# Performance work log

Hardware: AMD Instinct MI355X
Metric: run time of the kernel (lower is better)

The kernel has to match this reference:

```python
import jax, jax.numpy as jnp
from jax import lax
import numpy as np

D_MODEL = 1024
BATCH = 32
SEQ = 2048
DEPTH = 2
DEC_BATCH = 16
DEC_SEQ = 32
PAST_LEN = 4096

CHUNK = 64
PLE_DIM = 256
MLA_HEADS = 8
NOPE_DIM = 64
ROPE_DIM = 32
V_DIM = 64
Q_LORA = 384
KV_LORA = 256
ROPE_THETA = 10000.0
Q_BLOCK = 128
ATTN_SCALE = (NOPE_DIM + ROPE_DIM) ** -0.5
HG_HEADS = 4
HG_DK = 128
HG_DV = 128
HG_FDIM = HG_HEADS * HG_DK
HG_IDIM = HG_HEADS * HG_DV
HG_BLOCK = 16
N_GROUPS = 4
EXPERTS_PER_GROUP = 8
N_EXPERTS = N_GROUPS * EXPERTS_PER_GROUP
TOP_K = 2
D_EXPERT = 512
MOE_BLOCK = 128
DN_ALPHA = (2 * DEPTH) ** 0.25
DN_BETA = (8 * DEPTH) ** -0.25
EPS = 1e-6
SPLITS = (Q_LORA, KV_LORA, ROPE_DIM, HG_FDIM, HG_FDIM, HG_IDIM, HG_IDIM, D_MODEL, D_MODEL)
D_IN = Q_LORA + KV_LORA + ROPE_DIM + 2 * HG_FDIM + 2 * HG_IDIM + 2 * D_MODEL


def layernorm(x, g, b):
    xf = x.astype(jnp.float32)
    mu = xf.mean(-1, keepdims=True)
    var = jnp.square(xf - mu).mean(-1, keepdims=True)
    return ((xf - mu) * lax.rsqrt(var + EPS)).astype(x.dtype) * g + b


def rmsnorm(x, g):
    xf = x.astype(jnp.float32)
    return (xf * lax.rsqrt(jnp.square(xf).mean(-1, keepdims=True) + EPS)).astype(x.dtype) * g


def rope(x, pos):
    half = ROPE_DIM // 2
    inv = ROPE_THETA ** (-jnp.arange(half, dtype=jnp.float32) / half)
    ang = pos.astype(jnp.float32)[:, None] * inv[None, :]
    shape = (1, x.shape[1]) + (1,) * (x.ndim - 3) + (half,)
    c, s = jnp.cos(ang).reshape(shape), jnp.sin(ang).reshape(shape)
    xf = x.astype(jnp.float32)
    x1, x2 = xf[..., :half], xf[..., half:]
    return jnp.concatenate([x1 * c - x2 * s, x2 * c + x1 * s], axis=-1).astype(x.dtype)


def mla_prompt_attention(q_nope, q_rope, ckv, k_rope, w_uk, w_uv):
    B, S = ckv.shape[:2]
    k_nope = jnp.einsum('bsc,chn->bshn', ckv, w_uk)
    v = jnp.einsum('bsc,chv->bshv', ckv, w_uv)
    nqb = S // Q_BLOCK
    key_chunk = jnp.arange(S) // CHUNK

    def block(args):
        qn, qr, j = args
        s = jnp.einsum('bqhn,bkhn->bhqk', qn, k_nope) + jnp.einsum('bqhr,bkr->bhqk', qr, k_rope)
        s = s.astype(jnp.float32) * ATTN_SCALE
        q_chunk = (j * Q_BLOCK + jnp.arange(Q_BLOCK)) // CHUNK
        mask = key_chunk[None, :] <= q_chunk[:, None]
        p = jax.nn.softmax(jnp.where(mask, s, -jnp.inf), axis=-1).astype(v.dtype)
        return jnp.einsum('bhqk,bkhv->bqhv', p, v)

    qn_b = q_nope.reshape(B, nqb, Q_BLOCK, MLA_HEADS, NOPE_DIM).swapaxes(0, 1)
    qr_b = q_rope.reshape(B, nqb, Q_BLOCK, MLA_HEADS, ROPE_DIM).swapaxes(0, 1)
    out = lax.map(block, (qn_b, qr_b, jnp.arange(nqb)))
    return out.swapaxes(0, 1).reshape(B, S, MLA_HEADS * V_DIM)


def mla_sample_attention(q_nope, q_rope, ckv_all, krope_all, w_uk, w_uv):
    B, L = q_nope.shape[:2]
    q_lat = jnp.einsum('bqhn,chn->bqhc', q_nope, w_uk)
    s = jnp.einsum('bqhc,bkc->bhqk', q_lat, ckv_all) + jnp.einsum('bqhr,bkr->bhqk', q_rope, krope_all)
    p = jax.nn.softmax(s.astype(jnp.float32) * ATTN_SCALE, axis=-1).astype(ckv_all.dtype)
    lat = jnp.einsum('bhqk,bkc->bqhc', p, ckv_all)
    out = jnp.einsum('bqhc,chv->bqhv', lat, w_uv)
    return out.reshape(B, L, MLA_HEADS * V_DIM)


def hgrn2_lower_bounds(hg_lb):
    c = jnp.cumsum(jax.nn.softmax(hg_lb.astype(jnp.float32), axis=0), axis=0)
    return c - c[0:1]


def hgrn2_features(f_pre, q_pre, i_pre, lb):
    B, L, _ = f_pre.shape
    z = f_pre.astype(jnp.float32).reshape(B, L, HG_HEADS, HG_DK)
    lb = lb.reshape(HG_HEADS, HG_DK)
    log_f = jnp.logaddexp(jnp.log(lb), jnp.log1p(-lb) + jax.nn.log_sigmoid(z))
    k = (1.0 - lb) * jax.nn.sigmoid(-z)
    q = jax.nn.silu(q_pre.astype(jnp.float32)).reshape(B, L, HG_HEADS, HG_DK)
    v = i_pre.astype(jnp.float32).reshape(B, L, HG_HEADS, HG_DV)
    return q, k, v, log_f


def hgrn2_block(q, k, v, log_f, S0):
    L = q.shape[1]
    b = jnp.cumsum(log_f, axis=1)
    inter = jnp.einsum('blhk,bhkv->blhv', q * jnp.exp(b), S0)
    diff = b[:, :, None] - b[:, None, :]
    causal = (jnp.arange(L)[:, None] >= jnp.arange(L)[None, :])[None, :, :, None, None]
    decay = jnp.exp(jnp.where(causal, diff, -jnp.inf))
    A = jnp.einsum('bthk,btshk,bshk->bhts', q, decay, k)
    o = inter + jnp.einsum('bhts,bshv->bthv', A, v)
    b_end = b[:, -1]
    S = jnp.exp(b_end)[..., None] * S0 + jnp.einsum('bshk,bshv->bhkv', k * jnp.exp(b_end[:, None] - b), v)
    return o, S


def hgrn2_prompt(q, k, v, log_f):
    B, L = q.shape[:2]
    nb = L // HG_BLOCK

    def to_blocks(t):
        return t.reshape((B, nb, HG_BLOCK) + t.shape[2:]).swapaxes(0, 1)

    def step(S, blk):
        qb, kb, vb, fb = blk
        o, S = hgrn2_block(qb, kb, vb, fb, S)
        return S, o

    S0 = jnp.zeros((B, HG_HEADS, HG_DK, HG_DV), jnp.float32)
    S, o = lax.scan(step, S0, (to_blocks(q), to_blocks(k), to_blocks(v), to_blocks(log_f)))
    return o.swapaxes(0, 1).reshape(B, L, HG_HEADS, HG_DV), S


def moe_dispatch(xt, eidx, wts, w1, w3, w2):
    T, D = xt.shape
    A = T * TOP_K
    flat_e = eidx.reshape(A).astype(jnp.int32)
    flat_tok = jnp.repeat(jnp.arange(T, dtype=jnp.int32), TOP_K)
    flat_w = wts.reshape(A)
    order = jnp.argsort(flat_e)
    se, stok, sw = flat_e[order], flat_tok[order], flat_w[order]
    counts = jnp.zeros((N_EXPERTS,), jnp.int32).at[flat_e].add(1)
    start = jnp.cumsum(counts) - counts
    padded = (counts + MOE_BLOCK - 1) // MOE_BLOCK * MOE_BLOCK
    pend = jnp.cumsum(padded)
    pstart = pend - padded
    pos = pstart[se] + jnp.arange(A, dtype=jnp.int32) - start[se]
    n_blk = (A + N_EXPERTS * (MOE_BLOCK - 1) + MOE_BLOCK - 1) // MOE_BLOCK
    buf = jnp.zeros((n_blk * MOE_BLOCK, D), xt.dtype).at[pos].set(xt[stok])
    blk_e = jnp.searchsorted(pend, jnp.arange(n_blk, dtype=jnp.int32) * MOE_BLOCK, side='right')
    blk_e = jnp.minimum(blk_e, N_EXPERTS - 1)

    def expert_block(args):
        xb, e = args
        h = jax.nn.silu(xb @ w1[e]) * (xb @ w3[e])
        return h @ w2[e]

    out = lax.map(expert_block, (buf.reshape(n_blk, MOE_BLOCK, D), blk_e)).reshape(n_blk * MOE_BLOCK, D)
    return jnp.zeros((T, D), xt.dtype).at[stok].add(out[pos] * sw[:, None].astype(xt.dtype))


def hier_moe(x, w_rg, w_re, w1, w3, w2):
    B, L, D = x.shape
    xt = x.reshape(B * L, D)
    T = B * L
    g_prob = jax.nn.softmax((xt @ w_rg).astype(jnp.float32), axis=-1)
    g_top, g_idx = lax.top_k(g_prob, 1)
    e_logits = (xt @ w_re).astype(jnp.float32).reshape(T, N_GROUPS, EXPERTS_PER_GROUP)
    e_logits = jnp.take_along_axis(e_logits, g_idx[:, :, None], axis=1)[:, 0]
    e_top, e_idx = lax.top_k(jax.nn.softmax(e_logits, axis=-1), TOP_K)
    e_top = e_top / e_top.sum(-1, keepdims=True)
    wts = g_top * e_top
    eidx = g_idx * EXPERTS_PER_GROUP + e_idx
    return moe_dispatch(xt, eidx, wts, w1, w3, w2).reshape(B, L, D)


def trunk_layer(x, ple, pos, lp, lb, cache):
    B, L, _ = x.shape
    proj = x @ lp['w_in']
    cq, ckv, kr, f_pre, q_pre, i_pre, g_pre, ga, gb = jnp.split(proj, np.cumsum(SPLITS)[:-1].tolist(), axis=-1)
    q = (rmsnorm(cq, lp['q_norm']) @ lp['w_uq']).reshape(B, L, MLA_HEADS, NOPE_DIM + ROPE_DIM)
    q_nope, q_rope = q[..., :NOPE_DIM], rope(q[..., NOPE_DIM:], pos)
    ckv = rmsnorm(ckv, lp['kv_norm'])
    kr = rope(kr, pos)
    hq, hk, hv, hlogf = hgrn2_features(f_pre, q_pre, i_pre, lb)
    if cache is None:
        a = mla_prompt_attention(q_nope, q_rope, ckv, kr, lp['w_uk'], lp['w_uv'])
        o, S = hgrn2_prompt(hq, hk, hv, hlogf)
    else:
        ckv_all = jnp.concatenate([cache[0], ckv], axis=1)
        kr_all = jnp.concatenate([cache[1], kr], axis=1)
        a = mla_sample_attention(q_nope, q_rope, ckv_all, kr_all, lp['w_uk'], lp['w_uv'])
        o, S = hgrn2_block(hq, hk, hv, hlogf, cache[2].astype(jnp.float32))
    o = o * lax.rsqrt(jnp.square(o).mean(-1, keepdims=True) + EPS) * lp['hg_norm'].reshape(HG_HEADS, HG_DV).astype(jnp.float32)
    o = o * jax.nn.silu(g_pre.astype(jnp.float32)).reshape(B, L, HG_HEADS, HG_DV)
    o = o.reshape(B, L, HG_IDIM).astype(x.dtype)
    merged = jax.nn.sigmoid(ga) * (a @ lp['w_br_a']) + jax.nn.sigmoid(gb) * (o @ lp['w_br_b'])
    x = layernorm(DN_ALPHA * x + merged @ lp['w_out'], lp['ln1_g'], lp['ln1_b'])
    moe_out = hier_moe(x, lp['w_rg'], lp['w_re'], lp['w1'], lp['w3'], lp['w2'])
    ple_term = jax.nn.sigmoid(x @ lp['w_ple_gate']) * (ple @ lp['w_ple'])
    x = layernorm(DN_ALPHA * x + moe_out + ple_term, lp['ln2_g'], lp['ln2_b'])
    return x, ckv, kr, S.astype(x.dtype)


def setup_inputs(seed: int = 0) -> dict:
    key = jax.random.key(seed)
    ks = jax.random.split(key, 40)

    def nrm(k, shape, scale):
        return jax.random.normal(k, shape, jnp.float32) * scale

    col_scale = jnp.concatenate([
        jnp.ones((Q_LORA + KV_LORA + ROPE_DIM + 2 * HG_FDIM,), jnp.float32),
        jnp.full((HG_IDIM,), DN_BETA, jnp.float32),
        jnp.ones((HG_IDIM + 2 * D_MODEL,), jnp.float32)])
    return {
        'x_prompt': nrm(ks[0], (BATCH, SEQ, D_MODEL), 1.0),
# ... rest of the reference not shown
```

## Files before the change

### kernel.hip

```cpp
#include <hip/hip_runtime.h>
#include <hip/hip_cooperative_groups.h>
#include <stdint.h>
#include <stdio.h>
namespace cg = cooperative_groups;

#define DEVI __device__ __forceinline__
typedef unsigned short bf16_t;
typedef short bf16x8 __attribute__((ext_vector_type(8)));
typedef float f32x4 __attribute__((ext_vector_type(4)));
typedef float f32x16 __attribute__((ext_vector_type(16)));

constexpr int NTOK = 66048, TP = 65536, TS = 512;
constexpr int NCH = NTOK / 32;
constexpr int KPAD = 4160;
constexpr float DN_ALPHA = 1.4142135623730951f;
constexpr float EPS = 1e-6f;
constexpr float QSCALE = 0.10206207261596575f * 1.4426950408889634f;

constexpr size_t OUT_Y = 0;
constexpr size_t OUT_CKV_P = 67633152ull;
constexpr size_t OUT_KR_P = 101187584ull;
constexpr size_t OUT_ST_P = 105381888ull;
constexpr size_t OUT_CKV_S = 109576192ull;
constexpr size_t OUT_KR_S = 109838336ull;
constexpr size_t OUT_ST_S = 109871104ull;

constexpr size_t WO_IN = 0, WO_G = WO_IN + 2816ull * 1024, WO_UQ = WO_G + 2048ull * 1024, WO_KV = WO_UQ + 768ull * 384,
                 WO_BRA = WO_KV + 1024ull * 256, WO_BRB = WO_BRA + 1024ull * 512, WO_OUT = WO_BRB + 1024ull * 512,
                 WO_PG = WO_OUT + 1024ull * 1024, WO_PLE = WO_PG + 1024ull * 1024, WO_END = WO_PLE + 1024ull * 256;
static_assert(WO_END == 8945664ull, "small weights");

constexpr size_t al(size_t x) { return (x + 255) & ~size_t(255); }
constexpr size_t SZ_XB = (size_t)(NTOK + 1) * 1024 * 2, SZ_LIST = 32ull * NTOK * 4, SZ_KRS = 2ull * 16 * KPAD * 32 * 2,
                 SZ_G = (size_t)NTOK * 512 * 2, SZ_CQ = (size_t)NTOK * 384 * 2, SZ_CKR = (size_t)NTOK * 288 * 4,
                 SZ_FQ = (size_t)NTOK * 1024 * 2, SZ_CKVN = (size_t)NTOK * 256 * 2, SZ_KRB = (size_t)NTOK * 32 * 2,
                 SZ_QB = (size_t)NTOK * 768 * 2, SZ_AM = (size_t)NCH * 4 * 32 * 32 * 2, SZ_EB = (size_t)NCH * 4 * 128 * 4,
                 SZ_VT = 32ull * 8 * 64 * 2048 * 2, SZ_KNS = 16ull * KPAD * 512 * 2, SZ_VTS = 16ull * 8 * 64 * KPAD * 2,
                 SZ_PRE = (size_t)NTOK * 1024 * 4, SZ_WE = 3ull * 32 * 512 * 1024 * 2, SZ_H = 1064ull * 128 * 512 * 2,
                 SZ_YM = (size_t)NTOK * 2 * 1024 * 2;
constexpr size_t O_WS = 0;
constexpr size_t O_WR = O_WS + al(2 * WO_END * 2);
constexpr size_t O_ROPE = O_WR + al(2ull * 36 * 1024 * 4);
constexpr size_t O_CNT = O_ROPE + al(2080ull * 16 * 2 * 4);
constexpr size_t O_XB = O_CNT + 16384;
constexpr size_t O_LTOK = O_XB + al(SZ_XB);
constexpr size_t O_LW = O_LTOK + al(SZ_LIST);
constexpr size_t O_KRS = O_LW + al(SZ_LIST);
constexpr size_t O_G = O_KRS + al(SZ_KRS);
constexpr size_t O_VT2 = O_G + al(SZ_G);
constexpr size_t O_CQ = O_VT2 + al(SZ_G);
constexpr size_t O_CKR = O_CQ + al(SZ_CQ);
constexpr size_t O_FQ = O_CKR + al(SZ_CKR);
constexpr size_t O_CKVN = O_FQ + al(SZ_FQ);
constexpr size_t O_KRB = O_CKVN + al(SZ_CKVN);
constexpr size_t O_QB = O_KRB + al(SZ_KRB);
constexpr size_t O_QT = O_QB + al(SZ_QB);
constexpr size_t O_KHT = O_QT + al(SZ_G);
constexpr size_t O_AM = O_KHT + al(SZ_G);
constexpr size_t O_EB = O_AM + al(SZ_AM);
constexpr size_t O_KN = O_EB + al(SZ_EB);
constexpr size_t O_HO = O_KN + al(SZ_G);
constexpr size_t O_CCB = O_HO + al(SZ_G);
constexpr size_t WS_END = O_CCB + 16ull * 4096 * 256 * 2;
constexpr size_t O_VT = O_CQ;
constexpr size_t O_KNS = O_VT + al(SZ_VT);
constexpr size_t O_VTS = O_KNS + al(SZ_KNS);
constexpr size_t O_AO = O_VTS + al(SZ_VTS);
constexpr size_t O_MG = O_QB;
constexpr size_t O_PRE = O_G;
constexpr size_t O_WE = O_VTS;
constexpr size_t O_H = O_WE + al(SZ_WE);
constexpr size_t O_YM = O_H + al(SZ_H);
static_assert(O_AO + SZ_G <= O_KRB, "AO");
static_assert(O_AO >= O_VTS + SZ_VTS, "AO2");
static_assert(O_MG + SZ_XB <= O_KN, "MG");
static_assert(O_PRE + SZ_PRE <= O_WE, "PRE");
static_assert(O_YM + SZ_YM <= WS_END, "YM");
static_assert(WS_END <= (1ull << 30), "workspace");

struct Params { const float* in[31]; float* out_; unsigned char* ws_; };
typedef const __attribute__((address_space(4))) unsigned char* KAP;
#define PIN(i) (*(const float* const __attribute__((address_space(4)))*)(KA + 8 * (i)))

enum { I_XP = 0, I_XS, I_PP, I_PS, I_CCKV, I_CKR, I_ST, I_LN0G, I_LN0B, I_WIN, I_QN, I_WUQ, I_KVN, I_WUK, I_WUV, I_HGLB, I_HGN,
       I_WBRA, I_WBRB, I_WOUT, I_LN1G, I_LN1B, I_WRG, I_WRE, I_WE1, I_WE3, I_WE2, I_WPLE, I_WPG, I_LN2G, I_LN2B };

DEVI float bf2f(bf16_t h) { return __uint_as_float(((uint32_t)h) << 16); }
DEVI bf16_t f2bf(float f) { uint32_t u = __float_as_uint(f); u += 0x7fffu + ((u >> 16) & 1u); return (bf16_t)(u >> 16); }
typedef float f32x2_t __attribute__((ext_vector_type(2)));
typedef __bf16 bf16x2_t __attribute__((ext_vector_type(2)));
DEVI uint32_t pack2(float lo, float hi) { f32x2_t v = {lo, hi}; bf16x2_t b = __builtin_convertvector(v, bf16x2_t); return __builtin_bit_cast(uint32_t, b); }
DEVI float lo2f(uint32_t u) { return __uint_as_float(u << 16); }
DEVI float hi2f(uint32_t u) { return __uint_as_float(u & 0xffff0000u); }
DEVI float dpp_add_(float v, const int ctrl_sel) {
  const int iv = __float_as_int(v);
  int o;
  if (ctrl_sel == 0) o = __builtin_amdgcn_update_dpp(0, iv, 0xB1, 0xf, 0xf, true);
  else if (ctrl_sel == 1) o = __builtin_amdgcn_update_dpp(0, iv, 0x4E, 0xf, 0xf, true);
  else if (ctrl_sel == 2) o = __builtin_amdgcn_update_dpp(0, iv, 0x141, 0xf, 0xf, true);
  else o = __builtin_amdgcn_update_dpp(0, iv, 0x140, 0xf, 0xf, true);
  return v + __int_as_float(o);
}
DEVI float wave_sum(float v) {
  v = dpp_add_(v, 0);
  v = dpp_add_(v, 1);
  v = dpp_add_(v, 2);
  v = dpp_add_(v, 3);
  const int iv = __float_as_int(v);
  const float r0 = __int_as_float(__builtin_amdgcn_readlane(iv, 0)), r1 = __int_as_float(__builtin_amdgcn_readlane(iv, 16));
  const float r2 = __int_as_float(__builtin_amdgcn_readlane(iv, 32)), r3 = __int_as_float(__builtin_amdgcn_readlane(iv, 48));
  return (r0 + r1) + (r2 + r3);
}
DEVI float sigmoidf_(float x) { return 1.f / (1.f + __expf(-x)); }
DEVI float siluf_(float x) { return x / (1.f + __expf(-x)); }
DEVI f32x4 mfma16(bf16x8 a, bf16x8 b, f32x4 c) { return __builtin_amdgcn_mfma_f32_16x16x32_bf16(a, b, c, 0, 0, 0); }
DEVI f32x16 mfma32(bf16x8 a, bf16x8 b, f32x16 c) { return __builtin_amdgcn_mfma_f32_32x32x16_bf16(a, b, c, 0, 0, 0); }
DEVI bf16x8 mk8(uint32_t a, uint32_t b, uint32_t c, uint32_t d) { uint4 u = make_uint4(a, b, c, d); return *(bf16x8*)&u; }
DEVI bf16x8 mk8(uint2 lo, uint2 hi) { uint4 u = make_uint4(lo.x, lo.y, hi.x, hi.y); return *(bf16x8*)&u; }

constexpr int SMEM_GEMM = 2 * 2 * 128 * 72 * 2;
constexpr int SMEM_TOTAL = SMEM_GEMM + 2048;

template <bool SWAP, class RP>
DEVI void gemm_main(const int TIDX, const int BIDX, const int GDIM, f32x4 (&acc)[4][4], RP rowoff, const bf16_t* __restrict__ Bt, int ldb, int K, unsigned char* smem) {
  const int tid = TIDX;
  const int lane = tid & 63, w = tid >> 6, wr = w >> 1, wc = w & 1, li = lane & 15, lg = lane >> 4;
  const unsigned char* abase = rowoff.base;
  const unsigned char* bbase = (const unsigned char*)Bt;
  const uint32_t schunk = (uint32_t)((lane & 7) ^ (((lane >> 4) + 4 * (w & 1)) & 7)) * 16u;
  uint32_t ao0, ao1, ao2, ao3;
  const int rsub = w * 8 + (lane >> 3);
  ao0 = rowoff(rsub) + schunk; ao1 = rowoff(rsub + 32) + schunk; ao2 = rowoff(rsub + 64) + schunk; ao3 = rowoff(rsub + 96) + schunk;
  const uint32_t bo = (uint32_t)(rsub * ldb) * 2u + schunk, bstep = (uint32_t)(32 * ldb) * 2u;
  unsigned char* sbase = smem + w * 1024;
#define GM_STAGE(kt_, buf_)                                                                                                       \
  {                                                                                                                              \
    unsigned char* da_ = sbase + (buf_) * 32768;                                                                                 \
    unsigned char* db_ = da_ + 16384;                                                                                            \
    const uint32_t ko_ = (uint32_t)(kt_) * 128u;                                                                                 \
    __builtin_amdgcn_global_load_lds((const unsigned*)(abase + ao0 + ko_), (unsigned*)(da_), 16, 0, 0);                         \
    __builtin_amdgcn_global_load_lds((const unsigned*)(abase + ao1 + ko_), (unsigned*)(da_ + 4096), 16, 0, 0);                  \
    __builtin_amdgcn_global_load_lds((const unsigned*)(abase + ao2 + ko_), (unsigned*)(da_ + 8192), 16, 0, 0);                  \
    __builtin_amdgcn_global_load_lds((const unsigned*)(abase + ao3 + ko_), (unsigned*)(da_ + 12288), 16, 0, 0);                 \
    __builtin_amdgcn_global_load_lds((const unsigned*)(bbase + bo + ko_), (unsigned*)(db_), 16, 0, 0);                          \
    __builtin_amdgcn_global_load_lds((const unsigned*)(bbase + bo + bstep + ko_), (unsigned*)(db_ + 4096), 16, 0, 0);           \
    __builtin_amdgcn_global_load_lds((const unsigned*)(bbase + bo + 2u * bstep + ko_), (unsigned*)(db_ + 8192), 16, 0, 0);      \
    __builtin_amdgcn_global_load_lds((const unsigned*)(bbase + bo + 3u * bstep + ko_), (unsigned*)(db_ + 12288), 16, 0, 0);     \
  }
  const int nk = K >> 6;
  const int px = lg ^ (li >> 1);
  GM_STAGE(0, 0);
  for (int kt = 0; kt < nk; ++kt) {
    const int buf = kt & 1;
    asm volatile("s_waitcnt vmcnt(0)" ::: "memory");
    __syncthreads();
    if (kt + 1 < nk) GM_STAGE(kt + 1, buf ^ 1);
    const unsigned char* A = smem + buf * 32768 + (wr * 64 + li) * 128;
    const unsigned char* B = smem + buf * 32768 + 16384 + (wc * 64 + li) * 128;
#pragma unroll
    for (int ks = 0; ks < 2; ++ks) {
      const int po = (px ^ (ks * 4)) * 16;
      bf16x8 af[4], bfr[4];
#pragma unroll
      for (int i = 0; i < 4; ++i) {
        af[i] = *(const bf16x8*)(A + i * 2048 + po);
        bfr[i] = *(const bf16x8*)(B + i * 2048 + po);
      }
#pragma unroll
      for (int mi = 0; mi < 4; ++mi)
#pragma unroll
        for (int ni = 0; ni < 4; ++ni)
          acc[mi][ni] = SWAP ? mfma16(bfr[ni], af[mi], acc[mi][ni]) : mfma16(af[mi], bfr[ni], acc[mi][ni]);
    }
  }
  __syncthreads();
}
DEVI float zero_f() { float z = 0.f; asm volatile("" : "+v"(z)); return z; }
DEVI void zero_acc(f32x4 (&acc)[4][4]) {
  const float z = zero_f();
#pragma unroll
  for (int i = 0; i < 4; ++i)
#pragma unroll
    for (int j = 0; j < 4; ++j) acc[i][j] = (f32x4){z, z, z, z};
}
#define EPI_SWAP_BEGIN(m0, n0)                                                                     \
  {                                                                                                \
    const int _lane = TIDX & 63, _w = TIDX >> 6;                                     \
    const int _rb = (m0) + (_w >> 1) * 64 + (_lane & 15), _cb = (n0) + (_w & 1) * 64 + 4 * (_lane >> 4); \
    _Pragma("unroll") for (int mi = 0; mi < 4; ++mi) {                                             \
      const int row = _rb + mi * 16;                                                               \
      _Pragma("unroll") for (int ni = 0; ni < 4; ++ni) {                                           \
        const int col = _cb + ni * 16;
#define EPI_END } __builtin_amdgcn_sched_barrier(0); } }

struct RowLin {
  const unsigned char* base; uint32_t stride;
  DEVI uint32_t operator()(int r) const { return (uint32_t)r * stride; }
};

struct CMap {
  int mode;
  DEVI int operator()(int n) const {
    if (mode == 0) return n;
    if (mode == 1) return n < 672 ? n : (n < 768 ? -1 : n - 96);
    if (mode == 2) return n + 2720;
    if (n < 512) return (n >> 6) * 96 + (n & 63);
    const int m = n - 512, h = m >> 5, w = m & 31;
    return h * 96 + (w < 16 ? 64 + w : 80 + (w - 16));
  }
};
DEVI void transpose_tile(const int TIDX, const int BIDX, const int GDIM, const float* __restrict__ src, int ld, int K, bf16_t* __restrict__ dst, int k0, int n0, CMap cm,
                         const float* kscale, float* tile) {
  const int t = TIDX;
  {
    const int n4 = (t & 15) * 4, kr = t >> 4;
    const int sc = cm(n0 + n4);
#pragma unroll
    for (int p = 0; p < 4; ++p) {
      const int k = kr + 16 * p;
      float4 v = make_float4(0.f, 0.f, 0.f, 0.f);
      if (sc >= 0) {
        v = *(const float4*)(src + (size_t)(k0 + k) * ld + sc);
        if (kscale) { const float sck = kscale[k0 + k]; v.x *= sck; v.y *= sck; v.z *= sck; v.w *= sck; }
      }
      float* d = tile + k * 65 + n4;
      d[0] = v.x; d[1] = v.y; d[2] = v.z; d[3] = v.w;
    }
  }
  __syncthreads();
  {
    const int kc = (t & 7) * 8, nr = t >> 3;
#pragma unroll
    for (int q = 0; q < 2; ++q) {
      const int n = nr + 32 * q;
      const float* sp = tile + kc * 65 + n;
      const uint4 o = make_uint4(pack2(sp[0], sp[65]), pack2(sp[130], sp[195]), pack2(sp[260], sp[325]), pack2(sp[390], sp[455]));
      *(uint4*)(dst + (size_t)(n0 + n) * K + k0 + kc) = o;
    }
  }
  __syncthreads();
}
DEVI void run_transpose(const int TIDX, const int BIDX, const int GDIM, const float* src, int ld, int K, int N, bf16_t* dst, int mode, const float* kscale, float* tile) {
  const int nkt = K >> 6, tiles = nkt * (N >> 6);
  CMap cm{mode};
  for (int t = BIDX; t < tiles; t += GDIM) transpose_tile(TIDX, BIDX, GDIM, src, ld, K, dst, (t % nkt) * 64, (t / nkt) * 64, cm, kscale, tile);
}

DEVI void ln_inplace(float4 (&v)[4], const float* __restrict__ g, const float* __restrict__ b, int lane) {
  float s = 0.f;
#pragma unroll
  for (int j = 0; j < 4; ++j) s += v[j].x + v[j].y + v[j].z + v[j].w;
  s = wave_sum(s);
  const float mu = s * (1.f / 1024.f);
  float q = 0.f;
#pragma unroll
  for (int j = 0; j < 4; ++j) {
    float a = v[j].x - mu, bq = v[j].y - mu, cq = v[j].z - mu, d = v[j].w - mu;
    q += a * a + bq * bq + cq * cq + d * d;
  }
  q = wave_sum(q);
  const float rs = rsqrtf(q * (1.f / 1024.f) + EPS);
#pragma unroll
  for (int j = 0; j < 4; ++j) {
    const float4 gg = *(const float4*)(g + j * 256 + lane * 4), bb = *(const float4*)(b + j * 256 + lane * 4);
    v[j].x = (v[j].x - mu) * rs * gg.x + bb.x;
    v[j].y = (v[j].y - mu) * rs * gg.y + bb.y;
    v[j].z = (v[j].z - mu) * rs * gg.z + bb.z;
    v[j].w = (v[j].w - mu) * rs * gg.w + bb.w;
  }
}
DEVI void store_row(const float4 (&v)[4], float* x32, bf16_t* x16, int lane) {
#pragma unroll
  for (int j = 0; j < 4; ++j) {
    *(uint2*)(x16 + j * 256 + lane * 4) = make_uint2(pack2(v[j].x, v[j].y), pack2(v[j].z, v[j].w));
  }
}
DEVI float4 resid_plus(const uint2 xb, const uint2 mb) {
  return make_float4(lo2f(xb.x) * DN_ALPHA + lo2f(mb.x), hi2f(xb.x) * DN_ALPHA + hi2f(mb.x), lo2f(xb.y) * DN_ALPHA + lo2f(mb.y), hi2f(xb.y) * DN_ALPHA + hi2f(mb.y));
// ... 503 lines not shown
  const unsigned char* QT = WSB + O_QT;
  const unsigned char* KHT = WSB + O_KHT;
  const unsigned char* AM = WSB + O_AM;
  const unsigned char* EBp = WSB + O_EB;
  const unsigned char* VT2 = WSB + O_VT2;
  const unsigned char* G = WSB + O_G;
  bf16_t* HO = (bf16_t*)(WSB + O_HO);
  const float* hgn = PIN(I_HGN) + l * 512 + h * 128;
  float* sred = (float*)(smem + SMEM_GEMM);
  const int tid = TIDX, lane = tid & 63, w = tid >> 6, c = lane & 31, hh = lane >> 5;
  const int dvg = 32 * w + c;
  f32x16 S[4];
#pragma unroll
  for (int kt = 0; kt < 4; ++kt)
#pragma unroll
    for (int r = 0; r < 16; ++r) S[kt][r] = S0 ? S0[(size_t)(32 * kt + (r & 3) + 8 * (r >> 2) + 4 * hh) * 128 + dvg] : 0.f;
  float4 gn[4];
#pragma unroll
  for (int q = 0; q < 4; ++q) gn[q] = *(const float4*)(hgn + 32 * w + 8 * q + 4 * hh);
  const uint32_t lo16 = (uint32_t)lane * 16u;
  const uint32_t goff = (uint32_t)(w * 4 + (lane >> 4)) * 1024u + (uint32_t)h * 256u + (uint32_t)(lane & 15) * 16u;
#define HG_STAGE(ch_)                                                                                                                  \
  {                                                                                                                                    \
    unsigned char* st_ = smem + ((ch_) & 1) * STG + w * 1024;                                                                          \
    const size_t cid_ = (size_t)(g0 + (ch_)) * 4 + h;                                                                                  \
    const size_t grow_ = ((size_t)rowbase + (size_t)(ch_) * 32) * 1024;                                                                \
    __builtin_amdgcn_global_load_lds((const unsigned*)(QT + cid_ * 8192 + w * 1024 + lo16), (unsigned*)(st_), 16, 0, 0);              \
    __builtin_amdgcn_global_load_lds((const unsigned*)(QT + cid_ * 8192 + 4096 + w * 1024 + lo16), (unsigned*)(st_ + 4096), 16, 0, 0); \
    __builtin_amdgcn_global_load_lds((const unsigned*)(KHT + cid_ * 8192 + w * 1024 + lo16), (unsigned*)(st_ + 8192), 16, 0, 0);       \
    __builtin_amdgcn_global_load_lds((const unsigned*)(KHT + cid_ * 8192 + 4096 + w * 1024 + lo16), (unsigned*)(st_ + 12288), 16, 0, 0); \
    __builtin_amdgcn_global_load_lds((const unsigned*)(VT2 + cid_ * 8192 + w * 1024 + lo16), (unsigned*)(st_ + 16384), 16, 0, 0);      \
    __builtin_amdgcn_global_load_lds((const unsigned*)(VT2 + cid_ * 8192 + 4096 + w * 1024 + lo16), (unsigned*)(st_ + 20480), 16, 0, 0); \
    __builtin_amdgcn_global_load_lds((const unsigned*)(G + grow_ + goff), (unsigned*)(st_ + 24576), 16, 0, 0);                         \
    __builtin_amdgcn_global_load_lds((const unsigned*)(G + grow_ + 16384 + goff), (unsigned*)(st_ + 28672), 16, 0, 0);                 \
    if (w < 2) __builtin_amdgcn_global_load_lds((const unsigned*)(AM + cid_ * 2048 + w * 1024 + lo16), (unsigned*)(st_ + 32768), 16, 0, 0); \
    else if (w == 2) __builtin_amdgcn_global_load_lds((const unsigned*)(EBp + cid_ * 512 + lo16), (unsigned*)(smem + ((ch_) & 1) * STG + 34816), 16, 0, 0); \
  }
  HG_STAGE(0);
  for (int ch = 0; ch < nchunks; ++ch) {
    asm volatile("s_waitcnt vmcnt(0)" ::: "memory");
    __builtin_amdgcn_s_barrier();
    asm volatile("" ::: "memory");
    if (ch + 1 < nchunks) HG_STAGE(ch + 1);
    const unsigned char* st = smem + (ch & 1) * STG;
    bf16x8 vf[2], af[2];
#pragma unroll
    for (int s2 = 0; s2 < 2; ++s2) {
      vf[s2] = *(const bf16x8*)(st + 16384 + dvg * 64 + 32 * s2 + 16 * hh);
      af[s2] = *(const bf16x8*)(st + 32768 + c * 64 + 32 * s2 + 16 * hh);
    }
    f32x16 oT;
    const float zf = zero_f();
#pragma unroll
    for (int r = 0; r < 16; ++r) oT[r] = zf;
#pragma unroll
    for (int kt = 0; kt < 4; ++kt) {
#pragma unroll
      for (int s2 = 0; s2 < 2; ++s2) {
        const uint2 lo = *(const uint2*)(st + c * 256 + 64 * kt + 32 * s2 + 8 * hh);
        const uint2 hi = *(const uint2*)(st + c * 256 + 64 * kt + 32 * s2 + 16 + 8 * hh);
        const bf16x8 sa = mk8(pack2(S[kt][8 * s2 + 0], S[kt][8 * s2 + 1]), pack2(S[kt][8 * s2 + 2], S[kt][8 * s2 + 3]),
                              pack2(S[kt][8 * s2 + 4], S[kt][8 * s2 + 5]), pack2(S[kt][8 * s2 + 6], S[kt][8 * s2 + 7]));
        oT = mfma32(sa, mk8(lo, hi), oT);
      }
    }
#pragma unroll
    for (int s2 = 0; s2 < 2; ++s2) oT = mfma32(vf[s2], af[s2], oT);
#pragma unroll
    for (int kt = 0; kt < 4; ++kt) {
#pragma unroll
      for (int q = 0; q < 4; ++q) {
        const float4 e = *(const float4*)(st + 34816 + (32 * kt + 8 * q + 4 * hh) * 4);
        S[kt][4 * q + 0] *= e.x; S[kt][4 * q + 1] *= e.y; S[kt][4 * q + 2] *= e.z; S[kt][4 * q + 3] *= e.w;
      }
#pragma unroll
      for (int s2 = 0; s2 < 2; ++s2) {
        const bf16x8 kf = *(const bf16x8*)(st + 8192 + (32 * kt + c) * 64 + 32 * s2 + 16 * hh);
        S[kt] = mfma32(kf, vf[s2], S[kt]);
      }
    }
    float ss = 0.f;
#pragma unroll
    for (int r = 0; r < 16; ++r) ss += oT[r] * oT[r];
    ss += __shfl_xor(ss, 32);
    float* sr = sred + (ch & 1) * 128;
    if (lane < 32) sr[w * 32 + c] = ss;
    asm volatile("s_waitcnt lgkmcnt(0)" ::: "memory");
    __builtin_amdgcn_s_barrier();
    asm volatile("" ::: "memory");
    const float tot = sr[c] + sr[32 + c] + sr[64 + c] + sr[96 + c];
    const float rs = rsqrtf(tot * (1.f / 128.f) + EPS);
    const size_t row = (size_t)rowbase + ch * 32 + c;
#pragma unroll
    for (int q = 0; q < 4; ++q) {
      const int dv0 = 32 * w + 8 * q + 4 * hh;
      const uint2 gp = *(const uint2*)(st + 24576 + c * 256 + dv0 * 2);
      const float o0 = oT[4 * q + 0] * rs * gn[q].x * siluf_(lo2f(gp.x));
      const float o1 = oT[4 * q + 1] * rs * gn[q].y * siluf_(hi2f(gp.x));
      const float o2 = oT[4 * q + 2] * rs * gn[q].z * siluf_(lo2f(gp.y));
      const float o3 = oT[4 * q + 3] * rs * gn[q].w * siluf_(hi2f(gp.y));
      *(uint2*)(HO + row * 512 + h * 128 + dv0) = make_uint2(pack2(o0, o1), pack2(o2, o3));
    }
  }
#pragma unroll
  for (int kt = 0; kt < 4; ++kt)
#pragma unroll
    for (int r = 0; r < 16; ++r) Sout[(size_t)(32 * kt + (r & 3) + 8 * (r >> 2) + 4 * hh) * 128 + dvg] = S[kt][r];
  __syncthreads();
}

DEVI void phase_p4(const int TIDX, const int BIDX, const int GDIM, KAP KA, unsigned char* WSB, float* OUTB, int l, unsigned char* smem, int dup = 0) {
  const int q = BIDX & 7;
  int* qctr = (int*)(WSB + O_CNT) + 3072 + (l * 8 + q) * 32 + 16 * dup;
  int* sitem = (int*)(smem + SMEM_GEMM + 1024);
  const bf16_t* QB = (const bf16_t*)(WSB + O_QB);
  bf16_t* AO = (bf16_t*)(WSB + O_AO);
  const int total = 16 + 16 + 512 + 8;
  for (;;) {
    if (TIDX == 0) *sitem = atomicAdd(qctr, 1);
    __syncthreads();
    const int it = *sitem;
    __syncthreads();
    if (it >= total) break;
    if (it < 16) {
      const int i2 = q * 16 + it, b = i2 >> 2, h = i2 & 3;
      hgrn_item(TIDX, BIDX, GDIM, KA, WSB, OUTB, l, b * 64, 64, h, nullptr, OUTB + OUT_ST_P + ((size_t)(l * 32 + b) * 4 + h) * 16384, b * 2048, smem);
    } else if (it < 32) {
      const int b = it - 16, h = q;
      attn_item(TIDX, BIDX, GDIM, QB + h * 96, TP + b * 32, 32, 1, (const bf16_t*)(WSB + O_KNS) + (size_t)b * KPAD * 512 + h * 64,
                (const bf16_t*)(WSB + O_KRS) + ((size_t)l * 16 + b) * KPAD * 32,
                (const bf16_t*)(WSB + O_VTS) + (size_t)(b * 8 + h) * 64 * KPAD, KPAD, 4128, AO + h * 64, smem);
    } else if (it < 32 + 512) {
      const int jj = it - 32, b = jj >> 4, cp = 15 - (jj & 15), h = q;
      attn_item(TIDX, BIDX, GDIM, QB + h * 96, b * 2048 + cp * 128, 64, 2, (const bf16_t*)(WSB + O_KN) + (size_t)b * 2048 * 512 + h * 64,
                (const bf16_t*)(WSB + O_KRB) + (size_t)b * 2048 * 32,
                (const bf16_t*)(WSB + O_VT) + (size_t)(b * 8 + h) * 64 * 2048, 2048, 128 * (cp + 1), AO + h * 64, smem);
    } else {
      const int i2 = q * 8 + (it - 32 - 512), b = i2 >> 2, h = i2 & 3;
      hgrn_item(TIDX, BIDX, GDIM, KA, WSB, OUTB, l, 2048 + b, 1, h, PIN(I_ST) + ((size_t)(l * 16 + b) * 4 + h) * 16384,
                OUTB + OUT_ST_S + ((size_t)(l * 16 + b) * 4 + h) * 16384, TP + b * 32, smem);
    }
  }
}

DEVI void phase_p5(const int TIDX, const int BIDX, const int GDIM, KAP KA, unsigned char* WSB, float* OUTB, int l, unsigned char* smem) {
  const bf16_t* XB = (const bf16_t*)(WSB + O_XB);
  const bf16_t* AO = (const bf16_t*)(WSB + O_AO);
  const bf16_t* HO = (const bf16_t*)(WSB + O_HO);
  const bf16_t* W = (const bf16_t*)(WSB + O_WS) + (size_t)l * WO_END;
  bf16_t* MG = (bf16_t*)(WSB + O_MG);
  for (int item = (BIDX & 7) * (GDIM >> 3) + (BIDX >> 3); item < 516 * 8; item += GDIM) {
    const int mt = item >> 3, nt = item & 7, m0 = mt * 128, n0 = nt * 128;
    f32x4 acc[4][4];
    bf16_t* TMP = (bf16_t*)(WSB + O_G);
    RowLin rx{(const unsigned char*)(XB + (size_t)m0 * 1024), 2048};
    RowLin ra{(const unsigned char*)(AO + (size_t)m0 * 512), 1024};
    RowLin ro{(const unsigned char*)(HO + (size_t)m0 * 512), 1024};
    zero_acc(acc);
    gemm_main<true>(TIDX, BIDX, GDIM, acc, rx, W + WO_G + (size_t)n0 * 1024, 1024, 1024, smem);
    EPI_SWAP_BEGIN(m0, n0)
      const f32x4 a = acc[mi][ni];
      *(uint2*)(MG + (size_t)row * 1024 + col) = make_uint2(pack2(sigmoidf_(a[0]), sigmoidf_(a[1])), pack2(sigmoidf_(a[2]), sigmoidf_(a[3])));
    EPI_END
    zero_acc(acc);
    gemm_main<true>(TIDX, BIDX, GDIM, acc, rx, W + WO_G + (size_t)(1024 + n0) * 1024, 1024, 1024, smem);
    EPI_SWAP_BEGIN(m0, n0)
      const f32x4 a = acc[mi][ni];
      *(uint2*)(TMP + (size_t)row * 1024 + col) = make_uint2(pack2(sigmoidf_(a[0]), sigmoidf_(a[1])), pack2(sigmoidf_(a[2]), sigmoidf_(a[3])));
    EPI_END
    zero_acc(acc);
    gemm_main<true>(TIDX, BIDX, GDIM, acc, ra, W + WO_BRA + (size_t)n0 * 512, 512, 512, smem);
    EPI_SWAP_BEGIN(m0, n0)
      const f32x4 a = acc[mi][ni];
      const uint2 g = *(const uint2*)(MG + (size_t)row * 1024 + col);
      *(uint2*)(MG + (size_t)row * 1024 + col) = make_uint2(pack2(a[0] * lo2f(g.x), a[1] * hi2f(g.x)), pack2(a[2] * lo2f(g.y), a[3] * hi2f(g.y)));
    EPI_END
    zero_acc(acc);
    gemm_main<true>(TIDX, BIDX, GDIM, acc, ro, W + WO_BRB + (size_t)n0 * 512, 512, 512, smem);
    EPI_SWAP_BEGIN(m0, n0)
      const f32x4 a = acc[mi][ni];
      const uint2 g = *(const uint2*)(TMP + (size_t)row * 1024 + col), m = *(const uint2*)(MG + (size_t)row * 1024 + col);
      const float o0 = lo2f(m.x) + a[0] * lo2f(g.x), o1 = hi2f(m.x) + a[1] * hi2f(g.x), o2 = lo2f(m.y) + a[2] * lo2f(g.y), o3 = hi2f(m.y) + a[3] * hi2f(g.y);
      *(uint2*)(MG + (size_t)row * 1024 + col) = make_uint2(pack2(o0, o1), pack2(o2, o3));
    EPI_END
  }
}

DEVI void phase_p6(const int TIDX, const int BIDX, const int GDIM, KAP KA, unsigned char* WSB, float* OUTB, int l, unsigned char* smem) {
  const bf16_t* MG = (const bf16_t*)(WSB + O_MG);
  const bf16_t* W = (const bf16_t*)(WSB + O_WS) + (size_t)l * WO_END + WO_OUT;
  float* PRE = (float*)(WSB + O_PRE);
  for (int item = (BIDX & 7) * (GDIM >> 3) + (BIDX >> 3); item < 516 * 8; item += GDIM) {
    const int mt = item >> 3, nt = item & 7, m0 = mt * 128, n0 = nt * 128;
    f32x4 acc[4][4];
    zero_acc(acc);
    RowLin rp{(const unsigned char*)(MG + (size_t)m0 * 1024), 2048};
    gemm_main<true>(TIDX, BIDX, GDIM, acc, rp, W + (size_t)n0 * 1024, 1024, 1024, smem);
    EPI_SWAP_BEGIN(m0, n0)
      const f32x4 a = acc[mi][ni];
      *(uint2*)((bf16_t*)PRE + (size_t)row * 1024 + col) = make_uint2(pack2(a[0], a[1]), pack2(a[2], a[3]));
    EPI_END
  }
}

DEVI void phase_p7(const int TIDX, const int BIDX, const int GDIM, KAP KA, unsigned char* WSB, float* OUTB, int l, unsigned char* smem) {
  const int tid = TIDX, lane = tid & 63;
  {
    const float* PRE = (const float*)(WSB + O_PRE);
    bf16_t* XB = (bf16_t*)(WSB + O_XB);
    const float* WR = (const float*)(WSB + O_WR) + (size_t)l * 36 * 1024;
    int* cnt = (int*)(WSB + O_CNT) + 1024 + l * 1024;
    int* ltok = (int*)(WSB + O_LTOK);
    float* lw = (float*)(WSB + O_LW);
    const float* g1 = PIN(I_LN1G) + l * 1024; const float* b1 = PIN(I_LN1B) + l * 1024;
    const int wid = BIDX * 4 + (tid >> 6), nw = GDIM * 4;
    for (int r4 = wid; r4 < NTOK / 4; r4 += nw) {
      float4 v[4][4];
#pragma unroll
      for (int t = 0; t < 4; ++t) {
        const size_t row = (size_t)r4 * 4 + t;
#pragma unroll
        for (int j = 0; j < 4; ++j) v[t][j] = resid_plus(*(const uint2*)(XB + row * 1024 + j * 256 + lane * 4), *(const uint2*)((const bf16_t*)PRE + row * 1024 + j * 256 + lane * 4));
        ln_inplace(v[t], g1, b1, lane);
        store_row(v[t], OUTB + row * 1024, XB + row * 1024, lane);
      }
      float mine[4] = {0.f, 0.f, 0.f, 0.f};
#pragma unroll 4
      for (int c = 0; c < 36; ++c) {
        float4 wv[4];
#pragma unroll
        for (int j = 0; j < 4; ++j) wv[j] = *(const float4*)(WR + c * 1024 + j * 256 + lane * 4);
#pragma unroll
        for (int t = 0; t < 4; ++t) {
          float s = 0.f;
#pragma unroll
          for (int j = 0; j < 4; ++j) s += v[t][j].x * wv[j].x + v[t][j].y * wv[j].y + v[t][j].z * wv[j].z + v[t][j].w * wv[j].w;
          s = wave_sum(s);
          if (lane == c) mine[t] = s;
        }
      }
      int my_e = 0, my_tk = 0; float my_w = 0.f;
#pragma unroll
      for (int t = 0; t < 4; ++t) {
        const int tok = r4 * 4 + t;
        float gl[4];
#pragma unroll
        for (int j = 0; j < 4; ++j) gl[j] = __shfl(mine[t], j);
        int gi = 0; float gm = gl[0];
#pragma unroll
        for (int j = 1; j < 4; ++j) if (gl[j] > gm) { gm = gl[j]; gi = j; }
        float gs = 0.f;
#pragma unroll
        for (int j = 0; j < 4; ++j) gs += expf(gl[j] - gm);
        const float gtop = 1.f / gs;
        float el[8];
#pragma unroll
        for (int j = 0; j < 8; ++j) el[j] = __shfl(mine[t], 4 + gi * 8 + j);
        float em = el[0];
#pragma unroll
        for (int j = 1; j < 8; ++j) em = fmaxf(em, el[j]);
        float pe[8], es = 0.f;
#pragma unroll
        for (int j = 0; j < 8; ++j) { pe[j] = expf(el[j] - em); es += pe[j]; }
#pragma unroll
        for (int j = 0; j < 8; ++j) pe[j] = pe[j] / es;
        int i1 = 0; float p1 = pe[0];
#pragma unroll
        for (int j = 1; j < 8; ++j) if (pe[j] > p1) { p1 = pe[j]; i1 = j; }
        int i2 = -1; float p2 = -1.f;
#pragma unroll
        for (int j = 0; j < 8; ++j) if (j != i1 && pe[j] > p2) { p2 = pe[j]; i2 = j; }
        const float den = p1 + p2;
        if (lane == 2 * t) { my_e = gi * 8 + i1; my_w = gtop * (p1 / den); my_tk = tok * 2; }
        if (lane == 2 * t + 1) { my_e = gi * 8 + i2; my_w = gtop * (p2 / den); my_tk = tok * 2 + 1; }
      }
      if (lane < 8) {
        const int sl = atomicAdd(cnt + my_e * 32, 1);
        ltok[(size_t)my_e * NTOK + sl] = my_tk;
        lw[(size_t)my_e * NTOK + sl] = my_w;
      }
    }
  }
  {
    bf16_t* PLEB = (bf16_t*)(WSB + O_YM);
    const float* pp = PIN(I_PP) + (size_t)l * TP * 256;
    const float* ps = PIN(I_PS) + (size_t)l * TS * 256;
    const size_t tot_ = (size_t)NTOK * 64, str_ = (size_t)GDIM * 256;
    for (size_t i = (size_t)BIDX * 256 + tid; i < tot_; i += 4 * str_) {
      float4 v4[4];
#pragma unroll
      for (int k = 0; k < 4; ++k) {
        const size_t ii = i + k * str_ < tot_ ? i + k * str_ : i, e = ii * 4;
        v4[k] = e < (size_t)TP * 256 ? *(const float4*)(pp + e) : *(const float4*)(ps + (e - (size_t)TP * 256));
      }
#pragma unroll
      for (int k = 0; k < 4; ++k)
        if (i + k * str_ < tot_) *(uint2*)(PLEB + (i + k * str_) * 4) = make_uint2(pack2(v4[k].x, v4[k].y), pack2(v4[k].z, v4[k].w));
    }
  }
  {
    float* tile = (float*)smem;
    bf16_t* WE = (bf16_t*)(WSB + O_WE);
    CMap cm{0};
    for (int t = BIDX; t < 96 * 128; t += GDIM) {
      const int mat = t >> 7, tt = t & 127, kind = mat >> 5, e = mat & 31;
      const float* src = PIN(kind == 0 ? I_WE1 : (kind == 1 ? I_WE3 : I_WE2)) + ((size_t)l * 32 + e) * 524288;
      bf16_t* dst = WE + ((size_t)kind * 32 + e) * 524288;
      if (kind < 2) transpose_tile(TIDX, BIDX, GDIM, src, 512, 1024, dst, (tt & 15) * 64, (tt >> 4) * 64, cm, nullptr, tile);
      else transpose_tile(TIDX, BIDX, GDIM, src, 1024, 512, dst, (tt & 7) * 64, (tt >> 3) * 64, cm, nullptr, tile);
    }
  }
}

DEVI int moe_table(const int TIDX, const int BIDX, const int GDIM, KAP KA, unsigned char* WSB, float* OUTB, int l, int* tstart  ) {
  if (TIDX == 0) {
    const int* cnt = (const int*)(WSB + O_CNT) + 1024 + l * 1024;
    int acc = 0;
    for (int e = 0; e < 32; ++e) { tstart[e] = acc; acc += (cnt[e * 32] + 127) >> 7; }
    tstart[32] = acc;
  }
  __syncthreads();
  return tstart[32];
}
DEVI int moe_find(const int* tstart, int mt) {
  int e = 0;
  for (int i = 1; i < 32; ++i) if (mt >= tstart[i]) e = i;
  return e;
}
struct RowGather {
  const unsigned char* base; const int* ltok; int pos0; int cnt;
  DEVI uint32_t operator()(int r) const {
    const int pos = pos0 + r;
    return pos < cnt ? (uint32_t)(ltok[pos] >> 1) * 2048u : (uint32_t)NTOK * 2048u;
  }
};

DEVI void phase_p8(const int TIDX, const int BIDX, const int GDIM, KAP KA, unsigned char* WSB, float* OUTB, int l, unsigned char* smem) {
  int* tstart = (int*)(smem + SMEM_GEMM + 1024 + 64);
  const int NT = moe_table(TIDX, BIDX, GDIM, KA, WSB, OUTB, l, tstart);
  const bf16_t* XB = (const bf16_t*)(WSB + O_XB);
  const bf16_t* WE = (const bf16_t*)(WSB + O_WE);
  bf16_t* H = (bf16_t*)(WSB + O_H);
  const int* cnt = (const int*)(WSB + O_CNT) + 1024 + l * 1024;
  const int* ltok = (const int*)(WSB + O_LTOK);
  for (int item = (BIDX & 7) * (GDIM >> 3) + (BIDX >> 3); item < NT * 4; item += GDIM) {
    const int mt = item >> 2, nt = item & 3, e = moe_find(tstart, mt), lt = mt - tstart[e];
    RowGather rg{(const unsigned char*)XB, ltok + (size_t)e * NTOK, lt * 128, cnt[e * 32]};
    f32x4 acc[4][4];
    uint2 sg[4][4];
    zero_acc(acc);
    gemm_main<true>(TIDX, BIDX, GDIM, acc, rg, WE + ((size_t)e * 512 + nt * 128) * 1024, 1024, 1024, smem);
#pragma unroll
    for (int i = 0; i < 4; ++i)
#pragma unroll
      for (int j = 0; j < 4; ++j) sg[i][j] = make_uint2(pack2(siluf_(acc[i][j][0]), siluf_(acc[i][j][1])), pack2(siluf_(acc[i][j][2]), siluf_(acc[i][j][3])));
    zero_acc(acc);
    gemm_main<true>(TIDX, BIDX, GDIM, acc, rg, WE + ((size_t)(32 + e) * 512 + nt * 128) * 1024, 1024, 1024, smem);
    EPI_SWAP_BEGIN(mt * 128, nt * 128)
      const f32x4 a = acc[mi][ni];
      const uint2 g = sg[mi][ni];
      *(uint2*)(H + (size_t)row * 512 + col) = make_uint2(pack2(a[0] * lo2f(g.x), a[1] * hi2f(g.x)), pack2(a[2] * lo2f(g.y), a[3] * hi2f(g.y)));
    EPI_END
  }
  {
    const bf16_t* W = (const bf16_t*)(WSB + O_WS) + (size_t)l * WO_END;
    float* PRE = (float*)(WSB + O_PRE);
    for (int item = (BIDX & 7) * (GDIM >> 3) + (BIDX >> 3); item < 516 * 8; item += GDIM) {
      const int mt = item >> 3, nt = item & 7, m0 = mt * 128, n0 = nt * 128;
      f32x4 acc[4][4];
      uint2 gp[4][4];
      zero_acc(acc);
      RowLin rx{(const unsigned char*)(XB + (size_t)m0 * 1024), 2048};
      gemm_main<true>(TIDX, BIDX, GDIM, acc, rx, W + WO_PG + (size_t)n0 * 1024, 1024, 1024, smem);
#pragma unroll
      for (int i = 0; i < 4; ++i)
#pragma unroll
        for (int j = 0; j < 4; ++j) gp[i][j] = make_uint2(pack2(sigmoidf_(acc[i][j][0]), sigmoidf_(acc[i][j][1])), pack2(sigmoidf_(acc[i][j][2]), sigmoidf_(acc[i][j][3])));
      zero_acc(acc);
      RowLin rpl{(const unsigned char*)((const bf16_t*)(WSB + O_YM) + (size_t)m0 * 256), 512};
      gemm_main<true>(TIDX, BIDX, GDIM, acc, rpl, W + WO_PLE + (size_t)n0 * 256, 256, 256, smem);
      EPI_SWAP_BEGIN(m0, n0)
        const f32x4 a = acc[mi][ni];
        const uint2 g = gp[mi][ni];
        *(uint2*)((bf16_t*)PRE + (size_t)row * 1024 + col) = make_uint2(pack2(a[0] * lo2f(g.x), a[1] * hi2f(g.x)), pack2(a[2] * lo2f(g.y), a[3] * hi2f(g.y)));
      EPI_END
    }
  }
}

DEVI void phase_p9(const int TIDX, const int BIDX, const int GDIM, KAP KA, unsigned char* WSB, float* OUTB, int l, unsigned char* smem) {
  int* tstart = (int*)(smem + SMEM_GEMM + 1024 + 64);
  const int NT = moe_table(TIDX, BIDX, GDIM, KA, WSB, OUTB, l, tstart);
  const bf16_t* WE = (const bf16_t*)(WSB + O_WE) + 64ull * 524288;
  const bf16_t* H = (const bf16_t*)(WSB + O_H);
  bf16_t* YM = (bf16_t*)(WSB + O_YM);
  const int* cnt = (const int*)(WSB + O_CNT) + 1024 + l * 1024;
  const int* ltok = (const int*)(WSB + O_LTOK);
  const float* lw = (const float*)(WSB + O_LW);
  for (int item = (BIDX & 7) * (GDIM >> 3) + (BIDX >> 3); item < NT * 8; item += GDIM) {
    const int mt = item >> 3, nt = item & 7, e = moe_find(tstart, mt), lt = mt - tstart[e], ce = cnt[e * 32];
    f32x4 acc[4][4];
    zero_acc(acc);
    RowLin rp{(const unsigned char*)(H + (size_t)mt * 128 * 512), 1024};
    gemm_main<true>(TIDX, BIDX, GDIM, acc, rp, WE + ((size_t)e * 1024 + nt * 128) * 512, 512, 512, smem);
    EPI_SWAP_BEGIN(0, nt * 128)
      const int pos = lt * 128 + row;
      if (pos < ce) {
        const int tk = ltok[(size_t)e * NTOK + pos];
        const float wt = lw[(size_t)e * NTOK + pos];
        const f32x4 a = acc[mi][ni] * wt;
        *(uint2*)(YM + (size_t)tk * 1024 + col) = make_uint2(pack2(a[0], a[1]), pack2(a[2], a[3]));
      }
    EPI_END
  }
}

DEVI void phase_p10(const int TIDX, const int BIDX, const int GDIM, KAP KA, unsigned char* WSB, float* OUTB, int l) {
  const int tid = TIDX, lane = tid & 63;
  const float* PRE = (const float*)(WSB + O_PRE);
  const bf16_t* YM = (const bf16_t*)(WSB + O_YM);
  bf16_t* XB = (bf16_t*)(WSB + O_XB);
  const float* g2 = PIN(I_LN2G) + l * 1024; const float* b2 = PIN(I_LN2B) + l * 1024;
  const int wid = BIDX * 4 + (tid >> 6), nw = GDIM * 4;
  for (int row = wid; row < NTOK; row += 2 * nw) {
    const bool hb = row + nw < NTOK;
    const int rws[2] = {row, hb ? row + nw : row};
    float4 v[2][4];
    uint2 y0[2][4], y1[2][4];
#pragma unroll
    for (int k = 0; k < 2; ++k)
#pragma unroll
      for (int j = 0; j < 4; ++j) {
        v[k][j] = resid_plus(*(const uint2*)(XB + (size_t)rws[k] * 1024 + j * 256 + lane * 4), *(const uint2*)((const bf16_t*)PRE + (size_t)rws[k] * 1024 + j * 256 + lane * 4));
        y0[k][j] = *(const uint2*)(YM + (size_t)rws[k] * 2048 + j * 256 + lane * 4);
        y1[k][j] = *(const uint2*)(YM + (size_t)rws[k] * 2048 + 1024 + j * 256 + lane * 4);
      }
#pragma unroll
    for (int k = 0; k < 2; ++k) {
      if (k == 0 || hb) {
#pragma unroll
        for (int j = 0; j < 4; ++j) {
          v[k][j].x += lo2f(y0[k][j].x) + lo2f(y1[k][j].x); v[k][j].y += hi2f(y0[k][j].x) + hi2f(y1[k][j].x);
          v[k][j].z += lo2f(y0[k][j].y) + lo2f(y1[k][j].y); v[k][j].w += hi2f(y0[k][j].y) + hi2f(y1[k][j].y);
        }
        ln_inplace(v[k], g2, b2, lane);
        const size_t r = (size_t)rws[k];
        if (l == 0) store_row(v[k], OUTB + r * 1024, XB + r * 1024, lane);
        else {
#pragma unroll
          for (int j = 0; j < 4; ++j) *(float4*)(OUTB + r * 1024 + j * 256 + lane * 4) = v[k][j];
        }
      }
    }
  }
}

DEVI void* launder_ptr(const void* q) {
  uint32_t lo = (uint32_t)(uintptr_t)q, hi = (uint32_t)((uintptr_t)q >> 32);
  asm volatile("" : "+v"(lo), "+v"(hi));
  lo = __builtin_amdgcn_readfirstlane(lo);
  hi = __builtin_amdgcn_readfirstlane(hi);
  return (void*)(((uintptr_t)hi << 32) | lo);
// ... 115 lines not shown
```

Measured before the change: 8.376 ms.

## Keep branch gates in registers and batch two tiles per expert-weight transpose

The branch-merge phase now keeps each sigmoid gate tile in registers and interleaves the gate GEMMs with their branch GEMMs. This removes the bf16 round trips through the MG and TMP workspace buffers that earlier epilogues wrote and later ones read back. The expert-weight conversion replaces the generic transpose_tile call with an inline version that loads two 64x64 tiles per block iteration, stages them in padded LDS and writes packed bf16x8 rows. It also adds an empty asm barrier on the thread index in gemm_main, likely to steer register allocation. The costs are a higher register load (the 4x4 uint2 gate array held across a GEMM), which may lower occupancy, and more LDS per iteration in the transpose.

```diff
diff --git a/kernel.hip b/kernel.hip
--- a/kernel.hip
+++ b/kernel.hip
@@ -123,7 +123,8 @@
 
 template <bool SWAP, class RP>
 DEVI void gemm_main(const int TIDX, const int BIDX, const int GDIM, f32x4 (&acc)[4][4], RP rowoff, const bf16_t* __restrict__ Bt, int ldb, int K, unsigned char* smem) {
-  const int tid = TIDX;
+  int tid = TIDX;
+  asm volatile("" : "+v"(tid));
   const int lane = tid & 63, w = tid >> 6, wr = w >> 1, wc = w & 1, li = lane & 15, lg = lane >> 4;
   const unsigned char* abase = rowoff.base;
   const unsigned char* bbase = (const unsigned char*)Bt;
@@ -933,34 +934,34 @@
   for (int item = (BIDX & 7) * (GDIM >> 3) + (BIDX >> 3); item < 516 * 8; item += GDIM) {
     const int mt = item >> 3, nt = item & 7, m0 = mt * 128, n0 = nt * 128;
     f32x4 acc[4][4];
-    bf16_t* TMP = (bf16_t*)(WSB + O_G);
+    uint2 gp[4][4];
     RowLin rx{(const unsigned char*)(XB + (size_t)m0 * 1024), 2048};
     RowLin ra{(const unsigned char*)(AO + (size_t)m0 * 512), 1024};
     RowLin ro{(const unsigned char*)(HO + (size_t)m0 * 512), 1024};
     zero_acc(acc);
     gemm_main<true>(TIDX, BIDX, GDIM, acc, rx, W + WO_G + (size_t)n0 * 1024, 1024, 1024, smem);
-    EPI_SWAP_BEGIN(m0, n0)
-      const f32x4 a = acc[mi][ni];
-      *(uint2*)(MG + (size_t)row * 1024 + col) = make_uint2(pack2(sigmoidf_(a[0]), sigmoidf_(a[1])), pack2(sigmoidf_(a[2]), sigmoidf_(a[3])));
-    EPI_END
-    zero_acc(acc);
-    gemm_main<true>(TIDX, BIDX, GDIM, acc, rx, W + WO_G + (size_t)(1024 + n0) * 1024, 1024, 1024, smem);
-    EPI_SWAP_BEGIN(m0, n0)
-      const f32x4 a = acc[mi][ni];
-      *(uint2*)(TMP + (size_t)row * 1024 + col) = make_uint2(pack2(sigmoidf_(a[0]), sigmoidf_(a[1])), pack2(sigmoidf_(a[2]), sigmoidf_(a[3])));
-    EPI_END
+#pragma unroll
+    for (int i = 0; i < 4; ++i)
+#pragma unroll
+      for (int j = 0; j < 4; ++j) gp[i][j] = make_uint2(pack2(sigmoidf_(acc[i][j][0]), sigmoidf_(acc[i][j][1])), pack2(sigmoidf_(acc[i][j][2]), sigmoidf_(acc[i][j][3])));
     zero_acc(acc);
     gemm_main<true>(TIDX, BIDX, GDIM, acc, ra, W + WO_BRA + (size_t)n0 * 512, 512, 512, smem);
     EPI_SWAP_BEGIN(m0, n0)
       const f32x4 a = acc[mi][ni];
-      const uint2 g = *(const uint2*)(MG + (size_t)row * 1024 + col);
+      const uint2 g = gp[mi][ni];
       *(uint2*)(MG + (size_t)row * 1024 + col) = make_uint2(pack2(a[0] * lo2f(g.x), a[1] * hi2f(g.x)), pack2(a[2] * lo2f(g.y), a[3] * hi2f(g.y)));
     EPI_END
+    zero_acc(acc);
+    gemm_main<true>(TIDX, BIDX, GDIM, acc, rx, W + WO_G + (size_t)(1024 + n0) * 1024, 1024, 1024, smem);
+#pragma unroll
+    for (int i = 0; i < 4; ++i)
+#pragma unroll
+      for (int j = 0; j < 4; ++j) gp[i][j] = make_uint2(pack2(sigmoidf_(acc[i][j][0]), sigmoidf_(acc[i][j][1])), pack2(sigmoidf_(acc[i][j][2]), sigmoidf_(acc[i][j][3])));
     zero_acc(acc);
     gemm_main<true>(TIDX, BIDX, GDIM, acc, ro, W + WO_BRB + (size_t)n0 * 512, 512, 512, smem);
     EPI_SWAP_BEGIN(m0, n0)
       const f32x4 a = acc[mi][ni];
-      const uint2 g = *(const uint2*)(TMP + (size_t)row * 1024 + col), m = *(const uint2*)(MG + (size_t)row * 1024 + col);
+      const uint2 g = gp[mi][ni], m = *(const uint2*)(MG + (size_t)row * 1024 + col);
       const float o0 = lo2f(m.x) + a[0] * lo2f(g.x), o1 = hi2f(m.x) + a[1] * hi2f(g.x), o2 = lo2f(m.y) + a[2] * lo2f(g.y), o3 = hi2f(m.y) + a[3] * hi2f(g.y);
       *(uint2*)(MG + (size_t)row * 1024 + col) = make_uint2(pack2(o0, o1), pack2(o2, o3));
     EPI_END
@@ -1082,13 +1083,38 @@
   {
     float* tile = (float*)smem;
     bf16_t* WE = (bf16_t*)(WSB + O_WE);
-    CMap cm{0};
-    for (int t = BIDX; t < 96 * 128; t += GDIM) {
-      const int mat = t >> 7, tt = t & 127, kind = mat >> 5, e = mat & 31;
+    const int t = TIDX, n4 = (t & 15) * 4, kr = t >> 4, kc = (t & 7) * 8, nr = t >> 3;
+    for (int p = BIDX; p < 96 * 64; p += GDIM) {
+      const int mat = p >> 6, tp = (p & 63) * 2, kind = mat >> 5, e = mat & 31;
       const float* src = PIN(kind == 0 ? I_WE1 : (kind == 1 ? I_WE3 : I_WE2)) + ((size_t)l * 32 + e) * 524288;
       bf16_t* dst = WE + ((size_t)kind * 32 + e) * 524288;
-      if (kind < 2) transpose_tile(TIDX, BIDX, GDIM, src, 512, 1024, dst, (tt & 15) * 64, (tt >> 4) * 64, cm, nullptr, tile);
-      else transpose_tile(TIDX, BIDX, GDIM, src, 1024, 512, dst, (tt & 7) * 64, (tt >> 3) * 64, cm, nullptr, tile);
+      const int ld = kind < 2 ? 512 : 1024, K = kind < 2 ? 1024 : 512, nkt = K >> 6;
+      int k0[2], n0[2];
+#pragma unroll
+      for (int u = 0; u < 2; ++u) { const int tt = tp + u; k0[u] = (tt % nkt) * 64; n0[u] = (tt / nkt) * 64; }
+      float4 v[2][4];
+#pragma unroll
+      for (int u = 0; u < 2; ++u)
+#pragma unroll
+        for (int q = 0; q < 4; ++q) v[u][q] = *(const float4*)(src + (size_t)(k0[u] + kr + 16 * q) * ld + n0[u] + n4);
+#pragma unroll
+      for (int u = 0; u < 2; ++u)
+#pragma unroll
+        for (int q = 0; q < 4; ++q) {
+          float* d = tile + u * 4160 + (kr + 16 * q) * 65 + n4;
+          d[0] = v[u][q].x; d[1] = v[u][q].y; d[2] = v[u][q].z; d[3] = v[u][q].w;
+        }
+      __syncthreads();
+#pragma unroll
+      for (int u = 0; u < 2; ++u)
+#pragma unroll
+        for (int q = 0; q < 2; ++q) {
+          const int n = nr + 32 * q;
+          const float* sp = tile + u * 4160 + kc * 65 + n;
+          const uint4 o = make_uint4(pack2(sp[0], sp[65]), pack2(sp[130], sp[195]), pack2(sp[260], sp[325]), pack2(sp[390], sp[455]));
+          *(uint4*)(dst + (size_t)(n0[u] + n) * K + k0[u] + kc) = o;
+        }
+      __syncthreads();
     }
   }
 }
```

Result: no change. 8.248 ms (-1.5%).
